# Performance work log

Measured on AMD Instinct MI355X. Metric: run time of the kernel, lower is better.

The kernel has to match this reference:

```python
import math
import jax
import jax.numpy as jnp
from jax import lax
import numpy as np

D_MODEL = 2048
BATCH = 2
SEQ = 4096
DEPTH = 2

CHUNK = 64
EPS = 1e-6
MIX_WIDTH = D_MODEL
GROUP_WIDTH = MIX_WIDTH // 2

RET_HEADS = 4
RET_DK = GROUP_WIDTH // RET_HEADS
RET_DV = GROUP_WIDTH // RET_HEADS
ROPE_BASE = 10000.0
SGU_WINDOW = 128
SGU_GROUPS = 4
SGU_DG = GROUP_WIDTH // SGU_GROUPS
HG_HEADS = 8
HG_DK = GROUP_WIDTH // HG_HEADS
HG_DV = GROUP_WIDTH // HG_HEADS
DSA_HEADS = 8
DSA_DV = GROUP_WIDTH // DSA_HEADS
DSA_Q_RANK = 384
DSA_KV_RANK = 256
IDX_HEADS = 16
IDX_DIM = 64
TOPK_MAX = 256
Q_BLOCK = 128
REL_BUCKETS = 32
REL_MAX_DIST = 256
D_FF = ((-(-8 * D_MODEL // 3)) + 255) // 256 * 256

EVEN_IN = 4 * GROUP_WIDTH + 2 * GROUP_WIDTH
ODD_IN = 4 * GROUP_WIDTH + DSA_Q_RANK + DSA_KV_RANK + IDX_DIM + IDX_HEADS


F32 = jnp.float32


def rms_norm(x, g=None):
    xf = x.astype(F32)
    y = xf * lax.rsqrt(jnp.mean(xf * xf, axis=-1, keepdims=True) + EPS)
    if g is not None:
        y = y * g.astype(F32)
    return y.astype(x.dtype)


def layer_norm(x, g, b):
    xf = x.astype(F32)
    mu = jnp.mean(xf, axis=-1, keepdims=True)
    var = jnp.mean(jnp.square(xf - mu), axis=-1, keepdims=True)
    return ((xf - mu) * lax.rsqrt(var + EPS) * g.astype(F32) + b.astype(F32)).astype(x.dtype)


def rotary(x, pos):
    d = x.shape[-1]
    inv = ROPE_BASE ** (-jnp.arange(0, d, 2, dtype=F32) / d)
    ang = pos.astype(F32)[:, None] * inv[None, :]
    cos = jnp.cos(ang)[None, :, None, :]
    sin = jnp.sin(ang)[None, :, None, :]
    xf = x.astype(F32)
    x1, x2 = xf[..., : d // 2], xf[..., d // 2:]
    return jnp.concatenate([x1 * cos - x2 * sin, x1 * sin + x2 * cos], axis=-1)


def to_chunks(t, nc):
    b, s, h, d = t.shape
    return t.astype(F32).reshape(b, nc, CHUNK, h, d).transpose(1, 0, 3, 2, 4)


def from_chunks(t):
    nc, b, h, c, d = t.shape
    return t.transpose(1, 0, 3, 2, 4).reshape(b, nc * c, h, d)


def retention(q, k, v):
    b, s, h, dk = q.shape
    nc = s // CHUNK
    log_gamma = jnp.log(1.0 - 2.0 ** (-5.0 - jnp.arange(h, dtype=F32)))
    qc = to_chunks(q, nc)
    kc = to_chunks(k * (dk ** -0.5), nc)
    vc = to_chunks(v, nc)
    pos = jnp.arange(CHUNK, dtype=F32)
    d_intra = jnp.exp(log_gamma[:, None, None] * jnp.abs(pos[:, None] - pos[None, :]))
    scores = jnp.einsum('nbhid,nbhjd->nbhij', qc, kc) * d_intra[None, None]
    intra = jnp.einsum('nbhij,nbhje->nbhie', scores, vc)
    xi = jnp.exp(log_gamma[:, None] * (pos + 1.0))[None, :, :, None]
    zeta = jnp.exp(log_gamma[:, None] * (CHUNK - 1.0 - pos))[None, :, :, None]
    g_chunk = jnp.exp(log_gamma * CHUNK)[None, :, None, None]

    def step(state, inp):
        qi, ki, vi = inp
        cross = jnp.einsum('bhid,bhde->bhie', qi, state) * xi
        state = state * g_chunk + jnp.einsum('bhjd,bhje->bhde', ki * zeta, vi)
        return state, cross

    s0 = jnp.zeros((b, h, dk, v.shape[-1]), F32)
    _, cross = lax.scan(step, s0, (qc, kc, vc))
    return from_chunks(intra + cross)


def spatial_gating(u, v, ln_g, ln_b, w_s, b_s):
    b, s, _ = v.shape
    v = layer_norm(v, ln_g, ln_b).astype(F32)
    ch = jnp.arange(SGU_WINDOW) // CHUNK
    mask = ch[None, :] <= ch[:, None]
    w = jnp.where(mask[None], w_s.astype(F32), 0.0)
    vw = v.reshape(b, s // SGU_WINDOW, SGU_WINDOW, SGU_GROUPS, SGU_DG)
    mixed = jnp.einsum('gij,bnjgc->bnigc', w, vw) + b_s.astype(F32).T[None, None, :, :, None]
    return u.astype(F32) * mixed.reshape(b, s, GROUP_WIDTH)


def hgrn2(q, f_logits, i, lower_bound):
    b, s, h, dk = q.shape
    nc = s // CHUNK
    lb = lower_bound.astype(F32).reshape(h, dk)
    f = lb + (1.0 - lb) * jax.nn.sigmoid(f_logits.astype(F32))
    log_f = jnp.log(f)
    k = 1.0 - f
    qa = jax.nn.silu(q.astype(F32))
    qc, kc, lfc, vc = to_chunks(qa, nc), to_chunks(k, nc), to_chunks(log_f, nc), to_chunks(i, nc)
    causal = jnp.tril(jnp.ones((CHUNK, CHUNK), dtype=bool))

    def step(state, inp):
        qi, ki, lfi, vi = inp
        bcum = jnp.cumsum(lfi, axis=2)
        diff = bcum[:, :, :, None, :] - bcum[:, :, None, :, :]
        decay = jnp.exp(jnp.where(causal[:, :, None], diff, -jnp.inf))
        attn = jnp.einsum('bhtd,bhsd,bhtsd->bhts', qi, ki, decay)
        intra = jnp.einsum('bhts,bhse->bhte', attn, vi)
        cross = jnp.einsum('bhtd,bhde->bhte', qi * jnp.exp(bcum), state)
        blast = bcum[:, :, -1, :]
        state = state * jnp.exp(blast)[..., None] + jnp.einsum(
            'bhsd,bhse->bhde', ki * jnp.exp(blast[:, :, None, :] - bcum), vi)
        return state, intra + cross

    s0 = jnp.zeros((b, h, dk, i.shape[-1]), F32)
    _, out = lax.scan(step, s0, (qc, kc, lfc, vc))
    return from_chunks(out)


def rel_bucket(rel):
    nb = REL_BUCKETS // 2
    max_exact = nb // 2
    ret = jnp.where(rel > 0, nb, 0)
    n = jnp.abs(rel)
    nf = jnp.maximum(n, 1).astype(F32)
    large = max_exact + (jnp.log(nf / max_exact) / math.log(REL_MAX_DIST / max_exact)
                         * (nb - max_exact)).astype(jnp.int32)
    large = jnp.minimum(large, nb - 1)
    return ret + jnp.where(n < max_exact, n, large)


def dsa_attention(c_q, c_kv, k_idx, w_idx, cq_g, ckv_g, w_uq, qn_g, w_qidx, w_uv, rel_bias):
    b, s, _ = c_q.shape
    n_blk = s // Q_BLOCK
    k_sel = min(TOPK_MAX, s // 4)
    cq = rms_norm(c_q, cq_g).astype(F32)
    q = (cq @ w_uq.astype(F32)).reshape(b, s, DSA_HEADS, DSA_KV_RANK)
    q = rms_norm(q, qn_g)
    kv = rms_norm(c_kv, ckv_g).astype(F32)
    q_idx = (cq @ w_qidx.astype(F32)).reshape(b, s, IDX_HEADS, IDX_DIM)
    kix = k_idx.astype(F32)
    w_h = w_idx.astype(F32) * (IDX_HEADS ** -0.5)
    key_chunk = jnp.arange(s, dtype=jnp.int32) // CHUNK

    def blocks(t):
        return t.reshape((b, n_blk, Q_BLOCK) + t.shape[2:]).swapaxes(0, 1)

    def one_block(inp):
        qb, qib, wb, blk = inp
        t = blk * Q_BLOCK + jnp.arange(Q_BLOCK, dtype=jnp.int32)
        sc = jnp.einsum('bqhd,bsd->bqhs', qib, kix) * (IDX_DIM ** -0.5)
        sc = jnp.einsum('bqh,bqhs->bqs', wb, jax.nn.relu(sc))
        admissible = key_chunk[None, :] <= (t // CHUNK)[:, None]
        sc = jnp.where(admissible[None], sc, -jnp.inf)
        _, idx = lax.top_k(sc, k_sel)
        valid = (idx // CHUNK) <= (t // CHUNK)[None, :, None]
        kv_sel = jnp.take_along_axis(kv, idx.reshape(b, -1)[..., None], axis=1)
        kv_sel = kv_sel.reshape(b, Q_BLOCK, k_sel, DSA_KV_RANK)
        logits = jnp.einsum('bqhr,bqkr->bqhk', qb.astype(F32), kv_sel) * (DSA_KV_RANK ** -0.5)
        bias = rel_bias.astype(F32)[rel_bucket(idx - t[None, :, None])]
        logits = logits + bias.transpose(0, 1, 3, 2)
        logits = jnp.where(valid[:, :, None, :], logits, -jnp.inf)
        p = jax.nn.softmax(logits, axis=-1)
        return jnp.einsum('bqhk,bqkr->bqhr', p, kv_sel)

    o = lax.map(one_block, (blocks(q), blocks(q_idx), blocks(w_h), jnp.arange(n_blk, dtype=jnp.int32)))
    o = o.swapaxes(0, 1).reshape(b, s, DSA_HEADS, DSA_KV_RANK)
    return jnp.einsum('bshr,hrd->bshd', o, w_uv.astype(F32)).reshape(b, s, GROUP_WIDTH)


def even_mixer(h, pos, w_in, w_out, sgu_ln_g, sgu_ln_b, sgu_w_s, sgu_b_s):
    b, s, _ = h.shape
    z = h @ w_in
    q, k, v, g, u, vs = jnp.split(z, 6, axis=-1)
    q = rotary(q.reshape(b, s, RET_HEADS, RET_DK), pos)
    k = rotary(k.reshape(b, s, RET_HEADS, RET_DK), pos)
    ret = retention(q, k, v.reshape(b, s, RET_HEADS, RET_DV))
    ret = rms_norm(ret).reshape(b, s, GROUP_WIDTH) * jax.nn.silu(g.astype(F32))
    sgu = spatial_gating(jax.nn.gelu(u, approximate=False), jax.nn.gelu(vs, approximate=False),
                         sgu_ln_g, sgu_ln_b, sgu_w_s, sgu_b_s)
    mixed = jnp.concatenate([ret.astype(h.dtype), sgu.astype(h.dtype)], axis=-1)
    return mixed @ w_out


def odd_mixer(h, lb, w_in, w_out, hgrn_norm_g, cq_g, ckv_g, w_uq, qn_g, w_qidx, w_uv, rel_bias):
    b, s, _ = h.shape
    z = h @ w_in
    offs = [int(o) for o in np.cumsum([GROUP_WIDTH] * 4 + [DSA_Q_RANK, DSA_KV_RANK, IDX_DIM])]
    hq, hf, hi, hg, c_q, c_kv, k_idx, w_idx = jnp.split(z, offs, axis=-1)
    hg_out = hgrn2(hq.reshape(b, s, HG_HEADS, HG_DK), hf.reshape(b, s, HG_HEADS, HG_DK),
                   hi.reshape(b, s, HG_HEADS, HG_DV), lb)
    hg_out = rms_norm(hg_out, hgrn_norm_g.reshape(HG_HEADS, HG_DV)).reshape(b, s, GROUP_WIDTH)
    hg_out = hg_out * jax.nn.silu(hg.astype(F32))
    attn = dsa_attention(c_q, c_kv, k_idx, w_idx, cq_g, ckv_g, w_uq, qn_g, w_qidx, w_uv, rel_bias)
    mixed = jnp.concatenate([hg_out.astype(h.dtype), attn.astype(h.dtype)], axis=-1)
    return mixed @ w_out


def swiglu(h, wg, wu, wd):
    return (jax.nn.silu(h @ wg) * (h @ wu)) @ wd


def setup_inputs(seed: int = 0) -> dict:
    key = jax.random.key(seed)
    ks = iter(jax.random.split(key, 32))
    n_even = (DEPTH + 1) // 2
    n_odd = DEPTH // 2

    def nrm(shape, scale):
        return jax.random.normal(next(ks), shape, F32) * scale

    def gain(shape):
        return 1.0 + 0.01 * jax.random.normal(next(ks), shape, F32)

    return {
        "x": nrm((BATCH, SEQ, D_MODEL), 1.0),
        "ln_mix_g": gain((DEPTH, D_MODEL)),
        "ln_ffn_g": gain((DEPTH, D_MODEL)),
        "w_ffn_gate": nrm((DEPTH, D_MODEL, D_FF), D_MODEL ** -0.5),
        "w_ffn_up": nrm((DEPTH, D_MODEL, D_FF), D_MODEL ** -0.5),
        "w_ffn_down": nrm((DEPTH, D_FF, D_MODEL), D_FF ** -0.5),
        "rel_bias": nrm((REL_BUCKETS, DSA_HEADS), 0.2),
        "ev_w_in": nrm((n_even, D_MODEL, EVEN_IN), D_MODEL ** -0.5),
        "ev_w_out": nrm((n_even, MIX_WIDTH, D_MODEL), MIX_WIDTH ** -0.5),
        "sgu_ln_g": gain((n_even, GROUP_WIDTH)),
        "sgu_ln_b": nrm((n_even, GROUP_WIDTH), 0.01),
        "sgu_w_s": nrm((n_even, SGU_GROUPS, SGU_WINDOW, SGU_WINDOW), SGU_WINDOW ** -0.5),
        "sgu_b_s": gain((n_even, SGU_GROUPS, SGU_WINDOW)),
        "od_w_in": nrm((n_odd, D_MODEL, ODD_IN), D_MODEL ** -0.5),
        "od_w_out": nrm((n_odd, MIX_WIDTH, D_MODEL), MIX_WIDTH ** -0.5),
        "hgrn_lb": nrm((DEPTH, GROUP_WIDTH), 0.1),
        "hgrn_norm_g": gain((n_odd, GROUP_WIDTH)),
        "dsa_cq_g": gain((n_odd, DSA_Q_RANK)),
        "dsa_ckv_g": gain((n_odd, DSA_KV_RANK)),
        "dsa_w_uq": nrm((n_odd, DSA_Q_RANK, DSA_HEADS * DSA_KV_RANK), DSA_Q_RANK ** -0.5),
        "dsa_qnorm_g": gain((n_odd, DSA_KV_RANK)),
        "dsa_w_qidx": nrm((n_odd, DSA_Q_RANK, IDX_HEADS * IDX_DIM), DSA_Q_RANK ** -0.5),
# ... rest of the reference not shown
```

## Files before the change

kernel.hip:

```cpp
#include <hip/hip_runtime.h>
#include <hip/hip_cooperative_groups.h>
#include <cstdio>
#include <cstdint>
namespace cg = cooperative_groups;

#define LAS __attribute__((address_space(3)))
typedef unsigned short bf16;
typedef short bf16x8 __attribute__((ext_vector_type(8)));
typedef float f32x2 __attribute__((ext_vector_type(2)));
typedef float f32x4 __attribute__((ext_vector_type(4)));
typedef float f32x16 __attribute__((ext_vector_type(16)));
typedef unsigned u32x2 __attribute__((ext_vector_type(2)));
typedef unsigned u32x4 __attribute__((ext_vector_type(4)));

constexpr int BATCH = 2, SEQ = 4096, DM = 2048, M = BATCH * SEQ, FF = 5632;
constexpr int EVEN_IN = 6144, ODD_IN = 4816, ODD_PAD = 4864;
constexpr float EPS = 1e-6f;
constexpr int Z1_HQ = 0, Z1_HF = 1024, Z1_HI = 2048, Z1_HGATE = 3072, Z1_CQ = 4096, Z1_CKV = 4480, Z1_KIDX = 4736, Z1_WIDX = 4800;

__device__ __forceinline__ unsigned f2bf(float f) { unsigned u = __float_as_uint(f); return (u + 0x7fffu + ((u >> 16) & 1u)) >> 16; }
typedef __bf16 bf16x2_t __attribute__((ext_vector_type(2)));
__device__ __forceinline__ unsigned pk2(float lo, float hi) { const f32x2 v = {lo, hi}; const bf16x2_t b = __builtin_convertvector(v, bf16x2_t); return __builtin_bit_cast(unsigned, b); }
__device__ __forceinline__ bf16 f2bf1(float f) { return (bf16)(pk2(f, 0.f) & 0xffffu); }
__device__ __forceinline__ float bflo(unsigned w) { return __uint_as_float(w << 16); }
// ... 578 lines not shown
            _Pragma("unroll") for (int et = 0; et < 2; ++et) { u32x2 w; w.x = pk2(st[dt][et][0], st[dt][et][1]); w.y = pk2(st[dt][et][2], st[dt][et][3]); \
                *(LAS u32x2*)(STb + (16 * et + r) * LQ + dbase + 16 * dt + 4 * g) = w; } \
        const u32x2 inx = rin; f32x4 dec[DT]; \
        _Pragma("unroll") for (int dt = 0; dt < DT; ++dt) dec[dt] = HG ? rdec[dt] : (f32x4){0.f, 0.f, 0.f, 0.f}; \
        LDS_BAR(); \
        if ((c_) + 2 < 64) SCAN_LOAD((c_) + 2, rqe, rks, rvt, rin, rdec); \
          \
        const f32x4 accc = mma_tile(STb + 16 * te * LQ, LQ, Qe + 16 * ti * LQ, LQ, KS, (f32x4){0.f, 0.f, 0.f, 0.f}, r, g); \
        { const float xi = HG ? 1.0f : TAB[16 * ti + r + 1]; \
          u32x2 w; w.x = pk2(bflo(inx.x) + xi * accc[0], bfhi(inx.x) + xi * accc[1]); w.y = pk2(bflo(inx.y) + xi * accc[2], bfhi(inx.y) + xi * accc[3]); \
          *(u32x2*)(outp + (size_t)(c_) * 64 * 1024) = w; } \
          \
        const float g64 = HG ? 1.0f : TAB[64]; \
        _Pragma("unroll") for (int dt = 0; dt < DT; ++dt) \
            _Pragma("unroll") for (int et = 0; et < 2; ++et) { const int d0 = dbase + 16 * dt; \
                const f32x4 dd = HG ? dec[dt] : (f32x4){g64, g64, g64, g64}; \
                st[dt][et] = mma_tile(KsT + d0 * LT, LT, VT + 16 * et * LT, LT, 2, st[dt][et] * dd, r, g); } \
        LDS_BAR(); \
    } while (0)
    SCAN_LOAD(0, rqeA, rksA, rvtA, rinA, rdecA);
    SCAN_LOAD(1, rqeB, rksB, rvtB, rinB, rdecB);
    __syncthreads();
    for (int c = 0; c < 64; c += 2) {
        SCAN_STEP(c, rqeA, rksA, rvtA, rinA, rdecA);
        SCAN_STEP(c + 1, rqeB, rksB, rvtB, rinB, rdecB);
    }
#undef SCAN_STEP
#undef SCAN_LOAD
    __syncthreads();
}

__device__ __forceinline__ void sgu_item(const Args& a, LAS unsigned char* lds, int item, int tid, int lane, int wave) {
    constexpr int LW = 136;
    constexpr int O_W = 0, O_V = O_W + 128 * LW * 2, O_ST = O_V + 256 * LW * 2;
    LAS bf16* Wm = (LAS bf16*)(lds + O_W); LAS bf16* VnT = (LAS bf16*)(lds + O_V); LAS float* ST = (LAS float*)(lds + O_ST);
    const int win = item >> 2, grp = item & 3, r = lane & 15, g = lane >> 4;
    const bf16* Z = (const bf16*)(a.ws + WS_Z); bf16* MIX0 = (bf16*)(a.ws + WS_MIX0);
    const size_t tok0 = (size_t)win * 128;
    { const float* ws_ = a.in[I_SGU_WS] + (size_t)grp * 128 * 128;
      for (int u = tid; u < 128 * 16; u += 512) { const int i = u >> 4, j0 = (u & 15) * 8;
          const f32x4 w0 = *(const f32x4*)(ws_ + i * 128 + j0), w1 = *(const f32x4*)(ws_ + i * 128 + j0 + 4);
          const bool ok = (j0 >> 6) <= (i >> 6);
          u32x4 o; o.x = ok ? pk2(w0.x, w0.y) : 0u; o.y = ok ? pk2(w0.z, w0.w) : 0u; o.z = ok ? pk2(w1.x, w1.y) : 0u; o.w = ok ? pk2(w1.z, w1.w) : 0u;
          *(LAS u32x4*)(Wm + i * LW + j0) = o; } }
#pragma unroll 1
    for (int half = 0; half < 4; ++half) {
        u32x4 p0[4], p1[4];
#pragma unroll
        for (int tt = 0; tt < 4; ++tt) { const int j = wave * 16 + half * 4 + tt; const bf16* zr = Z + (tok0 + j) * EVEN_IN + 5120;
            p0[tt] = *(const u32x4*)(zr + lane * 8); p1[tt] = *(const u32x4*)(zr + 512 + lane * 8); }
        __builtin_amdgcn_sched_barrier(0);
#pragma unroll
        for (int tt = 0; tt < 4; ++tt) { const int j = wave * 16 + half * 4 + tt;
            float x[16];
#pragma unroll
            for (int e = 0; e < 4; ++e) { x[2 * e] = bflo(p0[tt][e]); x[2 * e + 1] = bfhi(p0[tt][e]); x[8 + 2 * e] = bflo(p1[tt][e]); x[8 + 2 * e + 1] = bfhi(p1[tt][e]); }
            float s = 0.f;
#pragma unroll
            for (int e = 0; e < 16; ++e) s += x[e];
            const float mean = wave_sum(s) * (1.0f / 1024.0f); float q = 0.f;
#pragma unroll
            for (int e = 0; e < 16; ++e) { const float dd = x[e] - mean; q += dd * dd; }
            const float var = wave_sum(q) * (1.0f / 1024.0f);
            if (lane == 0) { ST[2 * j] = mean; ST[2 * j + 1] = __builtin_amdgcn_rsqf(var + EPS); } } }
    __syncthreads();
    { const float* lng = a.in[I_SGU_LNG] + 256 * grp; const float* lnb = a.in[I_SGU_LNB] + 256 * grp;
      u32x4 pv[8];
#pragma unroll
      for (int k = 0; k < 8; ++k) { const int u = tid + 512 * k; const int j = u & 127, c0 = (u >> 7) * 8; pv[k] = *(const u32x4*)(Z + (tok0 + j) * EVEN_IN + 5120 + 256 * grp + c0); }
      __builtin_amdgcn_sched_barrier(0);
#pragma unroll
      for (int k = 0; k < 8; ++k) { const int u = tid + 512 * k; const int j = u & 127, c0 = (u >> 7) * 8; const u32x4 p = pv[k];
          const float mean = ST[2 * j], rstd = ST[2 * j + 1];
#pragma unroll
          for (int e = 0; e < 4; ++e) { const float x0 = (bflo(p[e]) - mean) * rstd * lng[c0 + 2 * e] + lnb[c0 + 2 * e], x1 = (bfhi(p[e]) - mean) * rstd * lng[c0 + 2 * e + 1] + lnb[c0 + 2 * e + 1];
              VnT[(c0 + 2 * e) * LW + j] = f2bf1(x0); VnT[(c0 + 2 * e + 1) * LW + j] = f2bf1(x1); } } }
    u32x2 upv[2][8];
#pragma unroll
    for (int q = 0; q < 2; ++q)
#pragma unroll
        for (int it = 0; it < 8; ++it) upv[q][it] = *(const u32x2*)(Z + (tok0 + 16 * it + r) * EVEN_IN + 4096 + 256 * grp + 16 * (2 * wave + q) + 4 * g);
    __syncthreads();
    const float* bs = a.in[I_SGU_BS] + 128 * grp;
#pragma unroll
    for (int q = 0; q < 2; ++q)
#pragma unroll
        for (int it = 0; it < 8; ++it) { const int ct = 2 * wave + q;
            const f32x4 acc = mma_tile(VnT + 16 * ct * LW, LW, Wm + 16 * it * LW, LW, 4, (f32x4){0.f, 0.f, 0.f, 0.f}, r, g);
            const int i = 16 * it + r, c = 16 * ct + 4 * g; const float bias = bs[i];
            const u32x2 up = upv[q][it];
            u32x2 w; w.x = pk2(bflo(up.x) * (acc[0] + bias), bfhi(up.x) * (acc[1] + bias)); w.y = pk2(bflo(up.y) * (acc[2] + bias), bfhi(up.y) * (acc[3] + bias));
            *(u32x2*)(MIX0 + (tok0 + i) * DM + 1024 + 256 * grp + c) = w; }
    __syncthreads();
}

template <bool HG>
__device__ __forceinline__ void postnorm_rows(const Args& a, int gw, int NGW, int lane) {
    asm volatile("" : "+v"(lane));
    const bf16* RAW = (const bf16*)(a.ws + WS_RAW); const bf16* Z = (const bf16*)(a.ws + WS_Z);
    bf16* O = (bf16*)(a.ws + (HG ? WS_MIX1 : WS_MIX0)); const int ldo = DM, ldz = HG ? ODD_PAD : EVEN_IN;
    f32x4 ng[4];
    if (HG) {
#pragma unroll
        for (int e = 0; e < 4; ++e) ng[e] = *(const f32x4*)(a.in[I_HG_NG] + 16 * lane + 4 * e); }
    for (int m0 = gw; m0 < M; m0 += 2 * NGW) {
        u32x4 p0[2], p1[2], g0[2], g1[2];
#pragma unroll
        for (int q = 0; q < 2; ++q) { const int m = (m0 + q * NGW < M) ? m0 + q * NGW : m0;
            const bf16* rr = RAW + (size_t)m * 1024 + 16 * lane; const bf16* gr = Z + (size_t)m * ldz + 3072 + 16 * lane;
            p0[q] = *(const u32x4*)rr; p1[q] = *(const u32x4*)(rr + 8); g0[q] = *(const u32x4*)gr; g1[q] = *(const u32x4*)(gr + 8); }
#pragma unroll
        for (int q = 0; q < 2; ++q) { const int m = m0 + q * NGW; if (m >= M) break;
            float x[16], gt[16];
#pragma unroll
            for (int e = 0; e < 4; ++e) { x[2 * e] = bflo(p0[q][e]); x[2 * e + 1] = bfhi(p0[q][e]); x[8 + 2 * e] = bflo(p1[q][e]); x[8 + 2 * e + 1] = bfhi(p1[q][e]);
                gt[2 * e] = bflo(g0[q][e]); gt[2 * e + 1] = bfhi(g0[q][e]); gt[8 + 2 * e] = bflo(g1[q][e]); gt[8 + 2 * e + 1] = bfhi(g1[q][e]); }
            float s = 0.f;
#pragma unroll
            for (int e = 0; e < 16; ++e) s += x[e] * x[e];
            s = HG ? row_sum8(s) : row_sum16(s);
            const float rstd = __builtin_amdgcn_rsqf(s * (HG ? (1.0f / 128.0f) : (1.0f / 256.0f)) + EPS);
            float y[16];
#pragma unroll
            for (int e = 0; e < 16; ++e) { float v = x[e] * rstd; if (HG) v *= ng[e >> 2][e & 3]; y[e] = v * (gt[e] * __builtin_amdgcn_rcpf(1.0f + __expf(-gt[e]))); }
            u32x4 o0, o1; o0.x = pk2(y[0], y[1]); o0.y = pk2(y[2], y[3]); o0.z = pk2(y[4], y[5]); o0.w = pk2(y[6], y[7]); o1.x = pk2(y[8], y[9]); o1.y = pk2(y[10], y[11]); o1.z = pk2(y[12], y[13]); o1.w = pk2(y[14], y[15]);
            bf16* op = O + (size_t)m * ldo + 16 * lane; *(u32x4*)op = o0; *(u32x4*)(op + 8) = o1; }
    }
}
__device__ __forceinline__ void kvn_rows(const Args& a, int gw, int NGW, int lane) {
    asm volatile("" : "+v"(lane));
    const bf16* Z = (const bf16*)(a.ws + WS_Z); bf16* KVN = (bf16*)(a.ws + WS_KVN);
    for (int m = gw; m < M; m += NGW) {
        const u32x2 p = *(const u32x2*)(Z + (size_t)m * ODD_PAD + Z1_CKV + 4 * lane);
        const float x0 = bflo(p.x), x1 = bfhi(p.x), x2 = bflo(p.y), x3 = bfhi(p.y);
        const float rstd = __builtin_amdgcn_rsqf(wave_sum(x0 * x0 + x1 * x1 + x2 * x2 + x3 * x3) * (1.0f / 256.0f) + EPS);
        const f32x4 gg = *(const f32x4*)(a.in[I_CKV_G] + 4 * lane);
        u32x2 w; w.x = pk2(x0 * rstd * gg.x, x1 * rstd * gg.y); w.y = pk2(x2 * rstd * gg.z, x3 * rstd * gg.w);
        *(u32x2*)(KVN + (size_t)m * 256 + 4 * lane) = w;
        { const bf16* cr = Z + (size_t)m * ODD_PAD + Z1_CQ; float s = 0.f;
#pragma unroll
          for (int e = 0; e < 6; ++e) { const float x = bf2f(cr[lane + 64 * e]); s += x * x; }
          s = wave_sum(s) * (1.0f / 384.0f); if (lane == 0) ((float*)(a.ws + WS_MSCQ))[m] = s; }
    }
}

__device__ __forceinline__ unsigned f2key(float f) { const unsigned u = __float_as_uint(f); return u ^ ((u >> 31) ? 0xffffffffu : 0x80000000u); }


__device__ __forceinline__ int wave_sum_i(int v) {
    v += __builtin_amdgcn_update_dpp(0, v, 0xB1, 0xF, 0xF, true); v += __builtin_amdgcn_update_dpp(0, v, 0x4E, 0xF, 0xF, true);
    v += __builtin_amdgcn_update_dpp(0, v, 0x141, 0xF, 0xF, true); v += __builtin_amdgcn_update_dpp(0, v, 0x140, 0xF, 0xF, true);
    return (__builtin_amdgcn_readlane(v, 0) + __builtin_amdgcn_readlane(v, 16)) + (__builtin_amdgcn_readlane(v, 32) + __builtin_amdgcn_readlane(v, 48));
}
template <int NREG>
__device__ __forceinline__ void select_top256(const LAS float* sq, int nk, unsigned short* so, int lane) {
    unsigned key[NREG];
#pragma unroll
    for (int i = 0; i < NREG; ++i) key[i] = (64 * i < nk) ? f2key(sq[64 * i + lane]) : 0u;
    unsigned T = 0u; bool exact = false;
    for (int bit = 31; bit >= 0 && !exact; --bit) {
        const unsigned cand = T | (1u << bit); int c = 0;
#pragma unroll
        for (int i = 0; i < NREG; ++i) c += (key[i] >= cand) ? 1 : 0;
        const int cnt = wave_sum_i(c);
        if (cnt >= 256) { T = cand; if (cnt == 256) exact = true; }
    }
    int cg = 0;
#pragma unroll
    for (int i = 0; i < NREG; ++i) cg += (key[i] > T) ? 1 : 0;
    const int cgt = wave_sum_i(cg);
    int need_eq = 256 - cgt, base = 0, eq_seen = 0;
    const unsigned long long lt_mask = (lane == 0) ? 0ull : (~0ull >> (64 - lane));
#pragma unroll
    for (int i = 0; i < NREG; ++i) {
        if (64 * i < nk) {
            const bool gt = key[i] > T, eq = key[i] == T;
            const unsigned long long meq = __ballot(eq);
            const bool take = gt || (eq && (eq_seen + __popcll(meq & lt_mask) < need_eq));
            const unsigned long long ms = __ballot(take);
            if (take) { const int pos = base + __popcll(ms & lt_mask); if (pos < 256) so[pos] = (unsigned short)(64 * i + lane); }
            base += __popcll(ms); eq_seen += __popcll(meq);
        }
    }
}

__device__ __forceinline__ void idx_group(const Args& a, LAS unsigned char* lds, int grp, int tid, int lane, int wave) {
    LAS float* sc = (LAS float*)lds;
    const bf16* Z = (const bf16*)(a.ws + WS_Z); const bf16* QI = (const bf16*)(a.ws + WS_QI);
    unsigned short* SEL = (unsigned short*)(a.ws + WS_SEL); int* NSEL = (int*)(a.ws + WS_NSEL);
    const int m0 = grp * 8, b = m0 >> 12, t0 = m0 & 4095, cq = t0 >> 6, nk = 64 * (cq + 1);
    const size_t kb0 = (size_t)b * SEQ;
    if (nk <= 256) {
        for (int u = tid; u < 8 * 256; u += 512) { const int q = u >> 8, s = u & 255; SEL[(size_t)(m0 + q) * 256 + s] = (unsigned short)(s < nk ? s : 0); }
        if (tid < 8) NSEL[m0 + tid] = nk;
        return;
    }
    const int r = lane & 31, hh = lane >> 5;
    const int qsel = (r >> 2) & 1, head = (r & 3) + 4 * (r >> 3);
    bf16x8 af[4][4]; float wv[4][16];
#pragma unroll
    for (int p = 0; p < 4; ++p) { const bf16* qrow = QI + (size_t)(m0 + 2 * p + qsel) * 1024 + head * 64 + 8 * hh;
#pragma unroll
        for (int s = 0; s < 4; ++s) af[p][s] = *(const bf16x8*)(qrow + 16 * s);
        const bf16* wrow = Z + (size_t)(m0 + 2 * p + hh) * ODD_PAD + Z1_WIDX;
        const u32x4 w0 = *(const u32x4*)wrow, w1 = *(const u32x4*)(wrow + 8);
#pragma unroll
        for (int e = 0; e < 4; ++e) { wv[p][2 * e] = bflo(w0[e]); wv[p][2 * e + 1] = bfhi(w0[e]); wv[p][8 + 2 * e] = bflo(w1[e]); wv[p][8 + 2 * e + 1] = bfhi(w1[e]); } }
    const int nkt = nk >> 5;
    bf16x8 bnx[4];
    { const bf16* krow = Z + (kb0 + 32 * wave + r) * ODD_PAD + Z1_KIDX + 8 * hh;
#pragma unroll
      for (int s = 0; s < 4; ++s) bnx[s] = *(const bf16x8*)(krow + 16 * s); }
    for (int kt = wave; kt < nkt; kt += 8) {
        bf16x8 bfr[4];
#pragma unroll
        for (int s = 0; s < 4; ++s) bfr[s] = bnx[s];
        { const int ktn = (kt + 8 < nkt) ? kt + 8 : kt; const bf16* krow = Z + (kb0 + 32 * ktn + r) * ODD_PAD + Z1_KIDX + 8 * hh;
#pragma unroll
          for (int s = 0; s < 4; ++s) bnx[s] = *(const bf16x8*)(krow + 16 * s); }
        __builtin_amdgcn_sched_barrier(0);
#pragma unroll
        for (int p = 0; p < 4; ++p) {
            f32x16 acc;
#pragma unroll
            for (int e = 0; e < 16; ++e) acc[e] = 0.f;
#pragma unroll
            for (int s = 0; s < 4; ++s) acc = __builtin_amdgcn_mfma_f32_32x32x16_bf16(af[p][s], bfr[s], acc, 0, 0, 0);
            float v = 0.f;
#pragma unroll
            for (int e = 0; e < 16; ++e) v += wv[p][e] * fmaxf(acc[e], 0.f);
            sc[(2 * p + hh) * 4096 + 32 * kt + r] = v;
        }
    }
    __syncthreads();
    { unsigned short* so = SEL + (size_t)(m0 + wave) * 256; const LAS float* sq = sc + wave * 4096;
      if (nk <= 1024) select_top256<16>(sq, nk, so, lane); else if (nk <= 2048) select_top256<32>(sq, nk, so, lane); else if (nk <= 3072) select_top256<48>(sq, nk, so, lane); else select_top256<64>(sq, nk, so, lane);
      if (lane == 0) NSEL[m0 + wave] = 256; }
    __syncthreads();
}

__device__ __forceinline__ int rel_bucket(int rel) {
    const int ret = rel > 0 ? 16 : 0; const int n = rel < 0 ? -rel : rel;
    if (n < 8) return ret + n;
    int large = 8 + (int)(logf((float)n / 8.0f) / 3.4657359027997265f * 8.0f);
    large = large < 15 ? large : 15;
    return ret + large;
}
__device__ __forceinline__ unsigned kv_fx(unsigned row) { return ((row & 3u) << 2) | ((row >> 2) & 3u); }
__device__ __forceinline__ unsigned kv_off(unsigned row, unsigned ch) { return 512u * row + 16u * (ch ^ kv_fx(row)); }
typedef short s16x4 __attribute__((ext_vector_type(4)));
__device__ __forceinline__ void attn_queries(const Args& a, LAS unsigned char* lds, int q_begin, int q_end, int tid, int lane, int wave) {
    asm volatile("" : "+v"(lane)); asm volatile("" : "+v"(tid));
    constexpr int WREG = 19840, O_PW = 16384, O_ZW = 16384 + 640, O_SW = 16384 + 640 + 64, O_QW = 16384 + 640 + 64 + 512, LQW = 136, LP = 40, O_BIAS = 8 * WREG;
    static_assert(O_BIAS + 1024 <= LDS_BYTES - 128, "attention LDS map");
    LAS unsigned char* KVc = lds + wave * WREG; LAS bf16* Pw = (LAS bf16*)(KVc + O_PW); LAS float* Zw = (LAS float*)(KVc + O_ZW); LAS unsigned short* SELw = (LAS unsigned short*)(KVc + O_SW); LAS bf16* Qw = (LAS bf16*)(KVc + O_QW); LAS float* BIAS = (LAS float*)(lds + O_BIAS);
    const bf16* QRAW = (const bf16*)(a.ws + WS_QRAW); const bf16* KVN = (const bf16*)(a.ws + WS_KVN);
    const unsigned short* SEL = (const unsigned short*)(a.ws + WS_SEL); const int* NSEL = (const int*)(a.ws + WS_NSEL); const float* MSCQ = (const float*)(a.ws + WS_MSCQ);
    bf16* OBUF = (bf16*)(a.ws + WS_OBUF);
    const int r = lane & 15, g = lane >> 4, part = lane & 31, sub = lane >> 5, hq = r & 7;
    const unsigned q4 = (unsigned)(lane & 15) >> 2, p4 = (unsigned)lane & 3u;
    if (tid < 256) BIAS[tid] = a.in[I_RELB][tid];
    __syncthreads();
    for (int m = q_begin + wave; m < q_end; m += 8) {
        const int t = m & 4095; const size_t kb0 = (size_t)(m >> 12) * SEQ;
        const int nch = __builtin_amdgcn_readfirstlane(NSEL[m]) >> 5;
        const unsigned short* selm = SEL + (size_t)m * 256;
        { const u32x2 sv = *(const u32x2*)((const char*)SEL + ((unsigned)m * 512u + 8u * (unsigned)lane)); *(LAS u32x2*)(SELw + 4 * lane) = sv; }
        asm volatile("" ::: "memory");
        bf16x8 qf[8];
        { u32x4 raw[8]; float ss = 0.f;
#pragma unroll
          for (int s = 0; s < 8; ++s) { raw[s] = *(const u32x4*)((const char*)QRAW + ((unsigned)m * 4096u + (unsigned)(512 * hq + 64 * s + 16 * g)));
#pragma unroll
              for (int e = 0; e < 4; ++e) { const float x0 = bflo(raw[s][e]), x1 = bfhi(raw[s][e]); ss += x0 * x0 + x1 * x1; } }
          ss += __shfl_xor(ss, 16); ss += __shfl_xor(ss, 32);
          const float rstd = __builtin_amdgcn_rsqf(ss * (1.0f / 256.0f) + EPS * (MSCQ[m] + EPS));
#pragma unroll
          for (int s = 0; s < 8; ++s) { const f32x4 g0 = *(const f32x4*)(a.in[I_QN_G] + 32 * s + 8 * g), g1 = *(const f32x4*)(a.in[I_QN_G] + 32 * s + 8 * g + 4);
              u32x4 w; w.x = pk2(bflo(raw[s].x) * rstd * g0.x, bfhi(raw[s].x) * rstd * g0.y); w.y = pk2(bflo(raw[s].y) * rstd * g0.z, bfhi(raw[s].y) * rstd * g0.w);
              w.z = pk2(bflo(raw[s].z) * rstd * g1.x, bfhi(raw[s].z) * rstd * g1.y); w.w = pk2(bflo(raw[s].w) * rstd * g1.z, bfhi(raw[s].w) * rstd * g1.w);
              qf[s] = __builtin_bit_cast(bf16x8, w); } }
        if (r < 8) {
#pragma unroll
            for (int s = 4; s < 8; ++s) *(LAS bf16x8*)(Qw + hq * LQW + 32 * (s - 4) + 8 * g) = qf[s]; }
        asm volatile("" ::: "memory");
        u32x4 pre[16];
        { u32x4 iw[4];
#pragma unroll
          for (int k = 0; k < 4; ++k) iw[k] = *(const LAS u32x4*)(SELw + 8 * k);
#pragma unroll
          for (int i = 0; i < 16; ++i) { const unsigned idx = (iw[i >> 2][i & 3] >> (16 * sub)) & 0xffffu; pre[i] = *(const u32x4*)((const char*)KVN + (((unsigned)kb0 + idx) * 512u + 16u * (unsigned)part)); } }
        f32x4 o[16]; f32x4 zs = (f32x4){0.f, 0.f, 0.f, 0.f};
#pragma unroll
        for (int c2 = 0; c2 < 16; ++c2) o[c2] = (f32x4){0.f, 0.f, 0.f, 0.f};
        const unsigned fxr = kv_fx((unsigned)r);
        for (int c = 0; c < nch; ++c) {
#pragma unroll
            for (int i = 0; i < 16; ++i) *(LAS u32x4*)(KVc + kv_off((unsigned)(2 * i + sub), (unsigned)part)) = pre[i];
            const int kp0 = (int)SELw[32 * c + r], kp1 = (int)SELw[32 * c + 16 + r];
            asm volatile("" ::: "memory");
            if (c + 1 < nch) { u32x4 iw[4];
#pragma unroll
                for (int k = 0; k < 4; ++k) iw[k] = *(const LAS u32x4*)(SELw + 32 * (c + 1) + 8 * k);
#pragma unroll
                for (int i = 0; i < 16; ++i) { const unsigned idx = (iw[i >> 2][i & 3] >> (16 * sub)) & 0xffffu; pre[i] = *(const u32x4*)((const char*)KVN + (((unsigned)kb0 + idx) * 512u + 16u * (unsigned)part)); } }
            f32x4 acc0 = (f32x4){0.f, 0.f, 0.f, 0.f}, acc1 = (f32x4){0.f, 0.f, 0.f, 0.f};
            { const LAS unsigned char* rowp0 = KVc + 512 * r; const LAS unsigned char* rowp1 = rowp0 + 512 * 16;
#pragma unroll
              for (int s = 0; s < 8; ++s) { const unsigned so = 16u * ((unsigned)(4 * s + g) ^ fxr);
                  const bf16x8 k0 = *(const LAS bf16x8*)(rowp0 + so), k1 = *(const LAS bf16x8*)(rowp1 + so);
                  const bf16x8 qs = (s < 4) ? qf[s] : *(const LAS bf16x8*)(Qw + hq * LQW + 32 * (s - 4) + 8 * g);
                  acc0 = __builtin_amdgcn_mfma_f32_16x16x32_bf16(qs, k0, acc0, 0, 0, 0); acc1 = __builtin_amdgcn_mfma_f32_16x16x32_bf16(qs, k1, acc1, 0, 0, 0); } }
            { const int gg = g & 1; const int b0 = rel_bucket(kp0 - t), b1 = rel_bucket(kp1 - t);
              const f32x4 bb0 = *(const LAS f32x4*)(BIAS + b0 * 8 + 4 * gg), bb1 = *(const LAS f32x4*)(BIAS + b1 * 8 + 4 * gg);
              f32x4 p0, p1;
#pragma unroll
              for (int jj = 0; jj < 4; ++jj) { p0[jj] = __expf(acc0[jj] * 0.0625f + bb0[jj] - 8.0f); p1[jj] = __expf(acc1[jj] * 0.0625f + bb1[jj] - 8.0f); }
              zs += p0 + p1;
              if (g < 2) {
#pragma unroll
                  for (int jj = 0; jj < 4; ++jj) { Pw[(4 * g + jj) * LP + r] = f2bf1(p0[jj]); Pw[(4 * g + jj) * LP + 16 + r] = f2bf1(p1[jj]); } } }
            asm volatile("" ::: "memory");
            { const bf16x8 pf = *(const LAS bf16x8*)(Pw + hq * LP + 8 * g);
              LAS unsigned char* kvp = KVc; asm volatile("" : "+v"(kvp));
              const unsigned row0 = 8u * g + q4, row1 = row0 + 4u;
#pragma unroll
              for (int c2 = 0; c2 < 16; ++c2) { const unsigned ch = 2u * c2 + (p4 >> 1);
                  const s16x4 a0 = __builtin_amdgcn_ds_read_tr16_b64_v4i16((LAS s16x4*)(kvp + kv_off(row0, ch) + 8u * (p4 & 1u)));
                  const s16x4 a1 = __builtin_amdgcn_ds_read_tr16_b64_v4i16((LAS s16x4*)(kvp + kv_off(row1, ch) + 8u * (p4 & 1u)));
                  const bf16x8 af = {a0[0], a0[1], a0[2], a0[3], a1[0], a1[1], a1[2], a1[3]};
                  o[c2] = __builtin_amdgcn_mfma_f32_16x16x32_bf16(af, pf, o[c2], 0, 0, 0); } }
            asm volatile("" ::: "memory");
        }
        { const float z0 = row_sum16(zs[0]), z1 = row_sum16(zs[1]), z2 = row_sum16(zs[2]), z3 = row_sum16(zs[3]);
          if (g < 2 && r == 0) { Zw[4 * g] = z0; Zw[4 * g + 1] = z1; Zw[4 * g + 2] = z2; Zw[4 * g + 3] = z3; }
          asm volatile("" ::: "memory");
          const float iz = 1.0f / Zw[hq];
          if (r < 8) { const unsigned oo = (unsigned)m * 4096u + (unsigned)(512 * r + 8 * g);
#pragma unroll
              for (int c2 = 0; c2 < 16; ++c2) { u32x2 w; w.x = pk2(o[c2][0] * iz, o[c2][1] * iz); w.y = pk2(o[c2][2] * iz, o[c2][3] * iz); *(u32x2*)((char*)OBUF + (oo + 32u * c2)) = w; } }
          asm volatile("" ::: "memory"); }
    }
    __syncthreads();
}

__device__ __forceinline__ void uv_project(const Args& a, int u_begin, int u_end, int u_step, int lane) {
    asm volatile("" : "+v"(lane));
    const bf16* OBUF = (const bf16*)(a.ws + WS_OBUF); const bf16* WUVT = (const bf16*)(a.ws + WS_WUVT); bf16* MIX1 = (bf16*)(a.ws + WS_MIX1);
    const int r = lane & 15, g = lane >> 4;
    for (int u = u_begin; u < u_end; u += u_step) { const int h = u & 7, mt = u >> 3;
        bf16x8 of[8];
#pragma unroll
        for (int s = 0; s < 8; ++s) of[s] = *(const bf16x8*)(OBUF + (size_t)(16 * mt + r) * 2048 + 256 * h + 32 * s + 8 * g);
#pragma unroll
        for (int np = 0; np < 4; ++np) { bf16x8 wf[2][8];
#pragma unroll
            for (int q = 0; q < 2; ++q) { const bf16* wr = WUVT + ((size_t)h * 128 + 16 * (2 * np + q) + r) * 256 + 8 * g;
#pragma unroll
                for (int s = 0; s < 8; ++s) wf[q][s] = *(const bf16x8*)(wr + 32 * s); }
            __builtin_amdgcn_sched_barrier(0);
#pragma unroll
            for (int q = 0; q < 2; ++q) { f32x4 acc = (f32x4){0.f, 0.f, 0.f, 0.f};
#pragma unroll
                for (int s = 0; s < 8; ++s) acc = __builtin_amdgcn_mfma_f32_16x16x32_bf16(wf[q][s], of[s], acc, 0, 0, 0);
                u32x2 w; w.x = pk2(acc[0], acc[1]); w.y = pk2(acc[2], acc[3]);
                *(u32x2*)(MIX1 + (size_t)(16 * mt + r) * DM + 1024 + 128 * h + 16 * (2 * np + q) + 4 * g) = w; }
            __builtin_amdgcn_sched_barrier(0); }
    }
}

#ifndef MK_SINGLE
#define MK_SINGLE 1
#endif
#ifndef PG8_SP2
#define PG8_SP2 true
#endif
#ifndef PG8_ALIGN
#define PG8_ALIGN true
#endif

__global__ void __launch_bounds__(512, 2) mk_fwd(Args a) {
    __builtin_assume(__builtin_amdgcn_workitem_id_y() == 0); __builtin_assume(__builtin_amdgcn_workitem_id_z() == 0);
    extern __shared__ __attribute__((aligned(16))) unsigned char lds_raw[];
    LAS unsigned char* lds = (LAS unsigned char*)lds_raw;
    cg::grid_group grid = cg::this_grid();
    const int tid = threadIdx.x, lane = tid & 63, wave = __builtin_amdgcn_readfirstlane(tid >> 6);
    const int G = gridDim.x, bx = blockIdx.x;
    const int gw = bx * 8 + wave, NGW = G * 8;
    unsigned char* ws = a.ws;
// ... 140 lines not shown
```

Before: 2.010 ms.

## Bit-slice top-256 radix select via 32x32 bit transpose of keys

Replaces the per-bit radix threshold search in the indexer's top-256 selection with a bit-sliced form. Each lane transposes its 32 (or 64) keys into bit planes, so every radix step becomes a few AND and popcount operations on candidate masks instead of 16 to 64 comparisons. Output order changes to per-lane bitmask order, compacted with a prefix scan. The transpose costs extra setup ALU work and more registers, and the tie-breaking order among equal keys differs from before.

```diff
diff --git a/kernel.hip b/kernel.hip
--- a/kernel.hip
+++ b/kernel.hip
@@ -754,36 +754,72 @@
     v += __builtin_amdgcn_update_dpp(0, v, 0x141, 0xF, 0xF, true); v += __builtin_amdgcn_update_dpp(0, v, 0x140, 0xF, 0xF, true);
     return (__builtin_amdgcn_readlane(v, 0) + __builtin_amdgcn_readlane(v, 16)) + (__builtin_amdgcn_readlane(v, 32) + __builtin_amdgcn_readlane(v, 48));
 }
-template <int NREG>
+__device__ __forceinline__ void transpose32(unsigned (&A)[32]) {
+    unsigned m = 0x0000FFFFu;
+#pragma unroll
+    for (int j = 16; j != 0; j >>= 1) {
+#pragma unroll
+        for (int k0 = 0; k0 < 32; ++k0) { if (k0 & j) continue; const unsigned t = (A[k0] ^ (A[k0 + j] >> j)) & m; A[k0] ^= t; A[k0 + j] ^= (t << j); }
+        m ^= (m << (j >> 1));
+    }
+}
+template <int NB>
 __device__ __forceinline__ void select_top256(const LAS float* sq, int nk, unsigned short* so, int lane) {
-    unsigned key[NREG];
-#pragma unroll
-    for (int i = 0; i < NREG; ++i) key[i] = (64 * i < nk) ? f2key(sq[64 * i + lane]) : 0u;
-    unsigned T = 0u; bool exact = false;
-    for (int bit = 31; bit >= 0 && !exact; --bit) {
-        const unsigned cand = T | (1u << bit); int c = 0;
-#pragma unroll
-        for (int i = 0; i < NREG; ++i) c += (key[i] >= cand) ? 1 : 0;
-        const int cnt = wave_sum_i(c);
-        if (cnt >= 256) { T = cand; if (cnt == 256) exact = true; }
-    }
-    int cg = 0;
-#pragma unroll
-    for (int i = 0; i < NREG; ++i) cg += (key[i] > T) ? 1 : 0;
-    const int cgt = wave_sum_i(cg);
-    int need_eq = 256 - cgt, base = 0, eq_seen = 0;
-    const unsigned long long lt_mask = (lane == 0) ? 0ull : (~0ull >> (64 - lane));
-#pragma unroll
-    for (int i = 0; i < NREG; ++i) {
-        if (64 * i < nk) {
-            const bool gt = key[i] > T, eq = key[i] == T;
-            const unsigned long long meq = __ballot(eq);
-            const bool take = gt || (eq && (eq_seen + __popcll(meq & lt_mask) < need_eq));
-            const unsigned long long ms = __ballot(take);
-            if (take) { const int pos = base + __popcll(ms & lt_mask); if (pos < 256) so[pos] = (unsigned short)(64 * i + lane); }
-            base += __popcll(ms); eq_seen += __popcll(meq);
+    unsigned P[NB][32], C[NB], G[NB];
+    const int nreg = nk >> 6;
+#pragma unroll
+    for (int b = 0; b < NB; ++b) {
+#pragma unroll
+        for (int k = 0; k < 32; ++k) { const int i = 32 * b + k; P[b][k] = (i < nreg) ? f2key(sq[64 * i + lane]) : 0u; }
+        const int nv = nreg - 32 * b; C[b] = (nv <= 0) ? 0u : (nv >= 32 ? 0xFFFFFFFFu : (0xFFFFFFFFu << (32 - nv))); G[b] = 0u;
+        transpose32(P[b]);
+    }
+    bool done = false;
+#pragma unroll
+    for (int p = 0; p < 32; ++p) {
+        if (!done) {
+            int c = 0; unsigned x[NB];
+#pragma unroll
+            for (int b = 0; b < NB; ++b) { x[b] = C[b] & P[b][p]; c += __popc(G[b] | x[b]); }
+            const int cnt = wave_sum_i(c);
+            if (cnt >= 256) {
+#pragma unroll
+                for (int b = 0; b < NB; ++b) C[b] = x[b];
+                if (cnt == 256) { done = true;
+#pragma unroll
+                    for (int b = 0; b < NB; ++b) { G[b] |= C[b]; C[b] = 0u; } }
+            } else {
+#pragma unroll
+                for (int b = 0; b < NB; ++b) { G[b] |= x[b]; C[b] &= ~P[b][p]; }
+            }
         }
     }
+    if (!done) {
+        int cg = 0, cc = 0;
+#pragma unroll
+        for (int b = 0; b < NB; ++b) { cg += __popc(G[b]); cc += __popc(C[b]); }
+        int need = 256 - wave_sum_i(cg); const int nc = wave_sum_i(cc);
+        if (nc == need) {
+#pragma unroll
+            for (int b = 0; b < NB; ++b) G[b] |= C[b];
+        } else {
+            const unsigned long long lt_mask = (lane == 0) ? 0ull : (~0ull >> (64 - lane));
+            for (int i = 0; i < nreg && need > 0; ++i) { const unsigned cb = (NB > 1 && i >= 32) ? C[NB - 1] : C[0]; const unsigned bit = 1u << (31 - (i & 31));
+                const bool eq = (cb & bit) != 0u; const unsigned long long meq = __ballot(eq);
+                if (eq && __popcll(meq & lt_mask) < need) { if (NB > 1 && i >= 32) G[NB - 1] |= bit; else G[0] |= bit; }
+                need -= __popcll(meq); }
+        }
+    }
+    int n = 0;
+#pragma unroll
+    for (int b = 0; b < NB; ++b) n += __popc(G[b]);
+    int inc = n;
+#pragma unroll
+    for (int d = 1; d < 64; d <<= 1) { const int t = __shfl_up(inc, d); if (lane >= d) inc += t; }
+    int pos = inc - n;
+#pragma unroll
+    for (int b = 0; b < NB; ++b) { unsigned m = G[b];
+        while (m) { const int beta = __builtin_ctz(m); const int k = 31 - beta; if (pos < 256) so[pos] = (unsigned short)(64 * (32 * b + k) + lane); ++pos; m &= m - 1u; } }
 }
 
 __device__ __forceinline__ void idx_group(const Args& a, LAS unsigned char* lds, int grp, int tid, int lane, int wave) {
@@ -836,7 +872,7 @@
     }
     __syncthreads();
     { unsigned short* so = SEL + (size_t)(m0 + wave) * 256; const LAS float* sq = sc + wave * 4096;
-      if (nk <= 1024) select_top256<16>(sq, nk, so, lane); else if (nk <= 2048) select_top256<32>(sq, nk, so, lane); else if (nk <= 3072) select_top256<48>(sq, nk, so, lane); else select_top256<64>(sq, nk, so, lane);
+      if (nk <= 2048) select_top256<1>(sq, nk, so, lane); else select_top256<2>(sq, nk, so, lane);
       if (lane == 0) NSEL[m0 + wave] = 256; }
     __syncthreads();
 }
```

Result: no change. 1.986 ms (-1.2%).
